# Kernel optimization log

Hardware: AMD Instinct MI355X
Metric: run time of the kernel (lower is better)

The kernel has to match this reference:

```python
"""Two-layer hybrid decoder trunk (interleaved + parallel token mixers, adaLN conditioning).

Layer 0 (even): one combined input projection -> [pool channels | q | k | v | SiLU gate];
  mixer A = causal multi-scale pooling (windows 2/4/8/16 over 4 channel groups, pool - identity,
  per-group linear map, per-channel scale), mixer B = strictly causal stick-breaking attention
  (16 heads x 64, no softmax, no positional encoding, swept in 128-query blocks). Branch outputs are
  concatenated, multiplied by SiLU(gate) and sent through one output projection.
Layer 1 (odd): mixer C = short gated convolution y = B * conv3(C * h), times SiLU(gate), output projection.
Every layer: x <- x + (1 + g_c) * Mixer(RMSNorm(x) * (1 + s_c) + m_c), where (m_c, s_c, g_c) come from the
per-sequence conditioning vector c. Final RMSNorm.

Inputs: x (BATCH, SEQ, D_MODEL) float32, c (BATCH, D_MODEL) float32, plus parameters.
Output: (BATCH, SEQ, D_MODEL).
"""
import jax, jax.numpy as jnp
from jax import lax
import numpy as np

D_MODEL = 1024
BATCH = 8
SEQ = 4096
DEPTH = 2

EXPAND = 2
D_INNER = EXPAND * D_MODEL
D_POOL = D_INNER // 2
D_SB = D_INNER - D_POOL
POOL_WINDOWS = (2, 4, 8, 16)
N_POOL_GROUPS = len(POOL_WINDOWS)
POOL_GROUP = D_POOL // N_POOL_GROUPS
SB_HEAD_DIM = 64
SB_HEADS = D_SB // SB_HEAD_DIM
SB_BLOCK = 128
CONV_WIDTH = 3
D_CONV = D_INNER
D_IN_EVEN = D_POOL + 3 * D_SB + D_INNER
D_IN_ODD = 3 * D_CONV + D_INNER
N_EVEN = (DEPTH + 1) // 2
N_ODD = DEPTH // 2
EPS = 1e-6


def rmsnorm(x, g):
    xf = x.astype(jnp.float32)
    y = xf * lax.rsqrt(jnp.mean(xf * xf, axis=-1, keepdims=True) + EPS)
    return (y * g.astype(jnp.float32)).astype(x.dtype)


def adaln_params(c, w, b):
    m = jax.nn.silu(c) @ w + b
    shift, scale, gate = jnp.split(m, 3, axis=-1)
    return shift[:, None, :], scale[:, None, :], gate[:, None, :]


def pool_mixer(u, w_grp, scale):
    bsz, s, _ = u.shape
    uf = u.astype(jnp.float32)
    cs = jnp.cumsum(uf, axis=1)
    pos = jnp.arange(s, dtype=jnp.float32)
    outs = []
    for gi, w in enumerate(POOL_WINDOWS):
        sl = slice(gi * POOL_GROUP, (gi + 1) * POOL_GROUP)
        cg = cs[..., sl]
        prev = jnp.pad(cg, ((0, 0), (w, 0), (0, 0)))[:, :s]
        count = jnp.minimum(pos + 1.0, float(w))[None, :, None]
        outs.append((cg - prev) / count - uf[..., sl])
    p = jnp.stack(outs, axis=2).astype(u.dtype)
    y = jnp.einsum('bsgc,gcd->bsgd', p, w_grp).reshape(bsz, s, D_POOL)
    return y * scale


def stick_breaking_attention(q, k, v):
    bsz, s, _, _ = q.shape
    qh, kh, vh = (jnp.swapaxes(t, 1, 2) for t in (q, k, v))
    inv_sqrt = 1.0 / np.sqrt(SB_HEAD_DIM).astype(np.float32)
    outs = []
    for blk in range(s // SB_BLOCK):
        q0 = blk * SB_BLOCK
        end = q0 + SB_BLOCK
        qb = qh[:, :, q0:end]
        kb = kh[:, :, :end]
        vb = vh[:, :, :end]
        z = jnp.einsum('bhqd,bhkd->bhqk', qb, kb).astype(jnp.float32) * inv_sqrt
        q_pos = jnp.arange(q0, end)[:, None]
        k_pos = jnp.arange(end)[None, :]
        causal = k_pos < q_pos
        log_fail = jnp.where(causal, -jax.nn.softplus(z), 0.0)
        after = lax.cumsum(log_fail, axis=3, reverse=True) - log_fail
        a = jnp.where(causal, jnp.exp(jax.nn.log_sigmoid(z) + after), 0.0)
        outs.append(jnp.einsum('bhqk,bhkd->bhqd', a.astype(vb.dtype), vb))
    o = jnp.concatenate(outs, axis=2)
    return jnp.swapaxes(o, 1, 2).reshape(bsz, s, SB_HEADS * SB_HEAD_DIM)


def even_mixer(h, w_in, pool_w, pool_scale, w_out):
    bsz, s, _ = h.shape
    proj = h @ w_in
    u_pool, q, k, v, gate = jnp.split(
        proj, [D_POOL, D_POOL + D_SB, D_POOL + 2 * D_SB, D_POOL + 3 * D_SB], axis=-1)
    y_pool = pool_mixer(u_pool, pool_w, pool_scale)
    shp = (bsz, s, SB_HEADS, SB_HEAD_DIM)
    y_sb = stick_breaking_attention(q.reshape(shp), k.reshape(shp), v.reshape(shp))
    y = jnp.concatenate([y_pool, y_sb], axis=-1) * jax.nn.silu(gate)
    return y @ w_out


def odd_mixer(h, w_in, conv_w, conv_b, w_out):
    s = h.shape[1]
    proj = h @ w_in
    gb, gc, u, gate = jnp.split(proj, [D_CONV, 2 * D_CONV, 3 * D_CONV], axis=-1)
    u = gc * u
    up = jnp.pad(u, ((0, 0), (CONV_WIDTH - 1, 0), (0, 0)))
    conv = conv_b + sum(up[:, j:j + s] * conv_w[j] for j in range(CONV_WIDTH))
    y = gb * conv * jax.nn.silu(gate)
    return y @ w_out


def setup_inputs(seed: int = 0) -> dict:
    key = jax.random.key(seed)
    ks = jax.random.split(key, 16)
    f32 = jnp.float32
    D = D_MODEL
    nrm = lambda k, shp, sc: jax.random.normal(k, shp, f32) * sc
    return {
        "x": nrm(ks[0], (BATCH, SEQ, D), 1.0),
        "c": nrm(ks[1], (BATCH, D), 1.0),
        "norm_g": 1.0 + nrm(ks[2], (DEPTH, D), 0.02),
        "ada_w": nrm(ks[3], (DEPTH, D, 3 * D), 0.1 * D ** -0.5),
        "ada_b": nrm(ks[4], (DEPTH, 3 * D), 0.01),
        "even_w_in": nrm(ks[5], (N_EVEN, D, D_IN_EVEN), D ** -0.5),
        "pool_w": nrm(ks[6], (N_EVEN, N_POOL_GROUPS, POOL_GROUP, POOL_GROUP), POOL_GROUP ** -0.5),
        "pool_scale": 1.0 + nrm(ks[7], (N_EVEN, D_POOL), 0.02),
        "even_w_out": nrm(ks[8], (N_EVEN, D_INNER, D), D_INNER ** -0.5),
        "odd_w_in": nrm(ks[9], (N_ODD, D, D_IN_ODD), D ** -0.5),
        "conv_w": nrm(ks[10], (N_ODD, CONV_WIDTH, D_CONV), CONV_WIDTH ** -0.5),
        "conv_b": nrm(ks[11], (N_ODD, D_CONV), 0.01),
        "odd_w_out": nrm(ks[12], (N_ODD, D_INNER, D), D_INNER ** -0.5),
        "final_g": 1.0 + nrm(ks[13], (D,), 0.02),
    }


def reference(x, c, norm_g, ada_w, ada_b, even_w_in, pool_w, pool_scale, even_w_out,
              odd_w_in, conv_w, conv_b, odd_w_out, final_g):
    for i in range(DEPTH):
        shift, scale, gate = adaln_params(c, ada_w[i], ada_b[i])
        h = rmsnorm(x, norm_g[i]) * (1.0 + scale) + shift
        j = i // 2
        if i % 2 == 0:
            y = even_mixer(h, even_w_in[j], pool_w[j], pool_scale[j], even_w_out[j])
        else:
            y = odd_mixer(h, odd_w_in[j], conv_w[j], conv_b[j], odd_w_out[j])
        x = x + ((1.0 + gate) * y).astype(x.dtype)
    return rmsnorm(x, final_g)
```

## Files before the change

### kernel.hip

```cpp
#include <hip/hip_runtime.h>
#include <hip/hip_cooperative_groups.h>
#include <cstdio>
#include <cstdint>
namespace pg8 {
#define PG8_LAS __attribute__((address_space(3)))
typedef unsigned short bf16_t;
typedef short bf16x8 __attribute__((ext_vector_type(8)));
typedef float f32x4 __attribute__((ext_vector_type(4)));
typedef unsigned u32x4 __attribute__((ext_vector_type(4)));
constexpr int BM = 256, BK = 64, HALF = 128, HTB = HALF * BK * 2  , STAGE_BYTES = 8 * HTB, NXCD = 8, WGM = 8;

__host__ __device__ __forceinline__ int lds_byte(int r, int c) { const int st = (r >> 4) * 2 + (c >> 5), rr = r & 15, cc = c & 31, ob = rr * 64 + cc * 2; return st * 1024 + (ob ^ (((ob >> 9) & 1) << 5)); }
__host__ __device__ __forceinline__ void stage_rc(int b, int& R, int& C) { const int st = b / 1024, sb = b % 1024, swz = sb ^ (((sb >> 9) & 1) << 5); R = (st >> 1) * 16 + swz / 64; C = (st & 1) * 32 + (swz % 64) / 2; }
__host__ __device__ __forceinline__ int perm32(int rho) { const int n = rho >> 4, i = rho & 15; return 8 * (i >> 2) + 4 * n + (i & 3); }

struct Unit { int pm, pn; };
struct Gemm { const bf16_t* A; const bf16_t* Bt; int M, N, K; };

struct StaticOrder {
    int nM, nN, nwg, G, c;
    __host__ __device__ void init(int M, int N, int G_, int c_) { nM = M / BM; nN = N / BM; nwg = nM * nN; G = G_; c = c_; }
    __host__ __device__ bool next(int i, Unit& u) const {
        const long L = (long)i * G + c; if (L >= nwg) return false;
        int wgid = (int)L; { const int q = nwg / NXCD, r = nwg % NXCD, xcd = wgid % NXCD, off = wgid / NXCD; wgid = (xcd < r ? xcd * (q + 1) : r * (q + 1) + (xcd - r) * q) + off; }
// ... 43 lines not shown
    bf16x8 At[4][2], B0[2][2], B1[2][2];
    const char* cA = (const char*)g.A + (size_t)cur.pm * tstep; const char* cB = (const char*)g.Bt + (size_t)cur.pn * tstep;
    S.a_ready(cur);
    if constexpr (SP2) {
        PG8_STAGE(PG8_SB(0, 0), cB, voffB); PG8_STAGE(PG8_SB(0, 1), cB + hstep, voffB); PG8_STAGE(PG8_SA(0, 0), cA, voffA); PG8_STAGE(PG8_SA(0, 1), cA + hstep, voffA);
        if (wr == 1) PG8_BAR;
        PG8_WAIT_V(2); PG8_BAR;
        PG8_STAGE(PG8_SB(1, 0), cB + kstep, voffB); PG8_STAGE(PG8_SA(1, 0), cA + kstep, voffA); PG8_STAGE(PG8_SB(1, 1), cB + hstep + kstep, voffB);
        PG8_WAIT_V(6); PG8_BAR;
    } else {
        PG8_STAGE(PG8_SB(0, 0), cB, voffB); PG8_STAGE(PG8_SA(0, 0), cA, voffA); PG8_STAGE(PG8_SB(0, 1), cB + hstep, voffB); PG8_STAGE(PG8_SA(0, 1), cA + hstep, voffA);
        if (wr == 1) PG8_BAR;
        PG8_WAIT_V(4); PG8_BAR;
        PG8_STAGE(PG8_SB(1, 0), cB + kstep, voffB); PG8_STAGE(PG8_SA(1, 0), cA + kstep, voffA); PG8_STAGE(PG8_SB(1, 1), cB + hstep + kstep, voffB);
        PG8_WAIT_V(6); PG8_BAR;
    }
    for (;;) {
        const bool has_next = S.next(ui + 1, nxt);
        const char* nA = has_next ? (const char*)g.A + (size_t)nxt.pm * tstep : cA; const char* nB = has_next ? (const char*)g.Bt + (size_t)nxt.pn * tstep : cB;
        for (int t = 0; t < nt; t += 2) {
            const bool last = (t == nt - 2);
            const char* a1 = cA + (size_t)(t + 1) * kstep;
            const char* a2 = last ? nA : cA + (size_t)(t + 2) * kstep; const char* b2 = last ? nB : cB + (size_t)(t + 2) * kstep;
            const char* a3 = a2 + kstep; const char* b3 = b2 + kstep;
            if (last && has_next) S.a_ready(nxt);
            if constexpr (SP2) {
            PG8_LDB(B0, 0, 0); PG8_LDB(B1, 0, 1); PG8_SCHED; PG8_LDA(At, 0, 0); PG8_STAGE(PG8_SA(1, 1), a1 + hstep, voffA);
            PG8_WAIT_V(8); PG8_WAIT_L(0); PG8_BAR; PG8_MMA(0, 0, At, B0); PG8_MMA(0, 1, At, B1); PG8_BAR; PG8_SCHED;
            PG8_LDA(At, 0, 1); PG8_STAGE(PG8_SB(0, 0), b2, voffB); PG8_STAGE(PG8_SB(0, 1), b2 + hstep, voffB); PG8_STAGE(PG8_SA(0, 0), a2, voffA);
            PG8_WAIT_V(8); PG8_WAIT_L(0); PG8_BAR; PG8_MMA(1, 0, At, B0); PG8_MMA(1, 1, At, B1); PG8_BAR; PG8_SCHED;
            PG8_LDB(B0, 1, 0); PG8_LDB(B1, 1, 1); PG8_SCHED; PG8_LDA(At, 1, 0); PG8_STAGE(PG8_SA(0, 1), a2 + hstep, voffA);
            PG8_WAIT_V(8); PG8_WAIT_L(0); PG8_BAR; PG8_MMA(0, 0, At, B0); PG8_MMA(0, 1, At, B1); PG8_BAR; PG8_SCHED;
            PG8_LDA(At, 1, 1); PG8_STAGE(PG8_SB(1, 0), b3, voffB); PG8_STAGE(PG8_SB(1, 1), b3 + hstep, voffB); PG8_STAGE(PG8_SA(1, 0), a3, voffA);
            PG8_WAIT_V(8); PG8_WAIT_L(0); PG8_BAR; PG8_MMA(1, 0, At, B0); PG8_MMA(1, 1, At, B1); PG8_BAR; PG8_SCHED;
            } else {
            PG8_LDB(B0, 0, 0); PG8_SCHED; PG8_LDA(At, 0, 0); PG8_STAGE(PG8_SA(1, 1), a1 + hstep, voffA);
            PG8_WAIT_L(8); PG8_BAR; PG8_WAIT_L(0); PG8_MMA(0, 0, At, B0); PG8_BAR; PG8_SCHED;
            PG8_LDB(B1, 0, 1); PG8_STAGE(PG8_SB(0, 0), b2, voffB);
            PG8_BAR; PG8_WAIT_L(0); PG8_MMA(0, 1, At, B1); PG8_BAR;
            PG8_LDA(At, 0, 1); PG8_STAGE(PG8_SA(0, 0), a2, voffA);
            PG8_BAR; PG8_WAIT_L(0); PG8_MMA(1, 0, At, B0); PG8_BAR; PG8_SCHED;
            PG8_STAGE(PG8_SB(0, 1), b2 + hstep, voffB);
            PG8_WAIT_V(6); PG8_BAR; PG8_MMA(1, 1, At, B1); PG8_BAR;
            PG8_LDB(B0, 1, 0); PG8_SCHED; PG8_LDA(At, 1, 0); PG8_STAGE(PG8_SA(0, 1), a2 + hstep, voffA);
            PG8_WAIT_L(8); PG8_BAR; PG8_WAIT_L(0); PG8_MMA(0, 0, At, B0); PG8_BAR; PG8_SCHED;
            PG8_LDB(B1, 1, 1); PG8_STAGE(PG8_SB(1, 0), b3, voffB);
            PG8_BAR; PG8_WAIT_L(0); PG8_MMA(0, 1, At, B1); PG8_BAR;
            PG8_LDA(At, 1, 1); PG8_STAGE(PG8_SA(1, 0), a3, voffA);
            PG8_BAR; PG8_WAIT_L(0); PG8_MMA(1, 0, At, B0); PG8_BAR; PG8_SCHED;
            PG8_STAGE(PG8_SB(1, 1), b3 + hstep, voffB);
            PG8_WAIT_V(6); PG8_BAR; PG8_MMA(1, 1, At, B1); PG8_BAR;
            }
        }
        if constexpr (ALIGN_EPI) { if (wr == 0) PG8_BAR; }
        if constexpr (!Epi::AFTER_DRAIN) { E(acc, cur, wr, wc, fr, fq); S.done(cur); }
        if (!has_next) break;
#pragma unroll
        for (int a = 0; a < 2; ++a)
#pragma unroll
            for (int b = 0; b < 2; ++b)
#pragma unroll
                for (int m = 0; m < 4; ++m)
#pragma unroll
                    for (int n = 0; n < 2; ++n) acc[a][b][m][n] = (f32x4){0.f, 0.f, 0.f, 0.f};
        cur = nxt; cA = nA; cB = nB; ++ui;
        if constexpr (ALIGN_EPI) { if (wr == 1) PG8_BAR; }
    }
    PG8_WAIT_V(0);
    if constexpr (!ALIGN_EPI) { if (wr == 0) PG8_BAR; }
    PG8_BAR;
    if constexpr (Epi::AFTER_DRAIN) { E.fused(acc, cur, wr, wc, fr, fq, lds, wid, lane); S.done(cur); }
#undef PG8_SA
#undef PG8_SB
#undef PG8_STAGE
#undef PG8_LDA
#undef PG8_LDB
#undef PG8_MMA
#undef PG8_WAIT_V
#undef PG8_WAIT_L
#undef PG8_BAR
#undef PG8_SCHED
}
}

namespace cg = cooperative_groups;
namespace mk {
using pg8::bf16_t; using pg8::bf16x8; using pg8::f32x4; using pg8::u32x4; using pg8::Unit; using pg8::Gemm;
typedef float f32x16 __attribute__((ext_vector_type(16)));
typedef float f32x2 __attribute__((ext_vector_type(2)));
typedef unsigned u32x2 __attribute__((ext_vector_type(2)));
typedef __bf16 bf16x2_t __attribute__((ext_vector_type(2)));

constexpr int D = 1024, NB = 8, S = 4096, M = NB * S, NT = 512;
constexpr float EPS = 1e-6f, LOG2E = 1.4426950408889634f, QSCALE = 0.125f * 1.4426950408889634f;
constexpr size_t MiB = 1ull << 20;
constexpr size_t WS_MOD = 0;
constexpr size_t WS_W0A = 256 * 1024;
constexpr size_t WS_WV  = WS_W0A + 10 * MiB;
constexpr size_t WS_WO0 = WS_WV + 2 * MiB;
constexpr size_t WS_WP  = WS_WO0 + 4 * MiB;
constexpr size_t WS_W1  = WS_WP + MiB / 2;
constexpr size_t WS_WO1 = WS_W1 + 16 * MiB;
constexpr size_t WS_H   = WS_WO1 + 4 * MiB;
constexpr size_t WS_BIG = WS_H + 64 * MiB;
constexpr size_t WS_U = WS_BIG, WS_Q = WS_BIG + 64 * MiB, WS_K = WS_BIG + 128 * MiB, WS_VT = WS_BIG + 192 * MiB, WS_G = WS_BIG + 256 * MiB;
constexpr size_t WS_UP = WS_BIG, WS_G1 = WS_BIG + 128 * MiB;
constexpr size_t WS_END = WS_BIG + 384 * MiB;

struct Args { const float* in[14]; float* out; unsigned char* ws; int ph_lo, ph_hi; };

#define MK_DI __device__ __forceinline__
MK_DI unsigned pk(float lo, float hi) { f32x2 v = {lo, hi}; return __builtin_bit_cast(unsigned, __builtin_convertvector(v, bf16x2_t)); }
MK_DI float bflo(unsigned w) { return __uint_as_float(w << 16); }
MK_DI float bfhi(unsigned w) { return __uint_as_float(w & 0xffff0000u); }
MK_DI float silu_f(float v) { return v * __builtin_amdgcn_rcpf(1.0f + __builtin_amdgcn_exp2f(-v * LOG2E)); }
MK_DI void unpack8(const u32x4 w, float (&f)[8]) { f[0] = bflo(w.x); f[1] = bfhi(w.x); f[2] = bflo(w.y); f[3] = bfhi(w.y); f[4] = bflo(w.z); f[5] = bfhi(w.z); f[6] = bflo(w.w); f[7] = bfhi(w.w); }
MK_DI u32x4 pack8(const float (&f)[8]) { u32x4 w; w.x = pk(f[0], f[1]); w.y = pk(f[2], f[3]); w.z = pk(f[4], f[5]); w.w = pk(f[6], f[7]); return w; }

MK_DI void p0_adaln(const float* c, const float* ada_w, const float* ada_b, float* mod, float* sm) {
    const int tid = threadIdx.x;
    for (int blk = blockIdx.x; blk < 192; blk += gridDim.x) {
        for (int i = tid; i < 8192; i += NT) sm[i] = silu_f(c[i]);
        __syncthreads();
        const int col = tid & 31, ks = tid >> 5;
        const int gcn = blk * 32 + col, l = gcn / 3072, n = gcn % 3072;
        float acc[8];
#pragma unroll
        for (int b = 0; b < 8; ++b) acc[b] = 0.f;
        const float* w = ada_w + (size_t)l * 1024 * 3072 + n;
        for (int kk = 0; kk < 64; ++kk) {
            const int k = ks + 16 * kk; const float wv = w[(size_t)k * 3072];
#pragma unroll
            for (int b = 0; b < 8; ++b) acc[b] += sm[b * 1024 + k] * wv;
        }
        float* red = sm + 8192;
#pragma unroll
        for (int b = 0; b < 8; ++b) red[(ks * 32 + col) * 8 + b] = acc[b];
        __syncthreads();
        if (tid < 256) {
            const int cc = tid & 31, b = tid >> 5; float s = 0.f;
            for (int k2 = 0; k2 < 16; ++k2) s += red[(k2 * 32 + cc) * 8 + b];
            const int g2 = blk * 32 + cc, l2 = g2 / 3072, n2 = g2 % 3072;
            mod[(l2 * 8 + b) * 3072 + n2] = s + ada_b[l2 * 3072 + n2];
        }
        __syncthreads();
    }
}

MK_DI void p0_transpose(const Args& a, float* sm) {
    const int tid = threadIdx.x;
    unsigned char* ws = a.ws;
    for (int t = blockIdx.x; t < 4672; t += gridDim.x) {
        const float* src; bf16_t* dst; int ld, K, tn, tk, mode;
        if (t < 1280)      { src = a.in[5];  ld = 6144; K = 1024; tn = t >> 4; tk = t & 15; mode = 0; dst = (bf16_t*)(ws + WS_W0A); }
        else if (t < 1536) { const int u = t - 1280; src = a.in[5] + 3072; ld = 6144; K = 1024; tn = u >> 4; tk = u & 15; mode = 1; dst = (bf16_t*)(ws + WS_WV); }
        else if (t < 2048) { const int u = t - 1536; src = a.in[8];  ld = 1024; K = 2048; tn = u >> 5; tk = u & 31; mode = 1; dst = (bf16_t*)(ws + WS_WO0); }
        else if (t < 2112) { const int u = t - 2048, g = u >> 4, r = u & 15; src = a.in[6] + g * 65536; ld = 256; K = 256; tn = r >> 2; tk = r & 3; mode = 1; dst = (bf16_t*)(ws + WS_WP) + g * 65536; }
        else if (t < 4160) { const int u = t - 2112; src = a.in[9];  ld = 8192; K = 1024; tn = u >> 4; tk = u & 15; mode = 2; dst = (bf16_t*)(ws + WS_W1); }
        else               { const int u = t - 4160; src = a.in[12]; ld = 1024; K = 2048; tn = u >> 5; tk = u & 31; mode = 1; dst = (bf16_t*)(ws + WS_WO1); }
        const int nn = tid & 63, n1 = tn * 64 + nn, kr = tid >> 6;
        int col;
        if (mode == 0) col = n1 < 3072 ? n1 : n1 + 1024;
        else if (mode == 1) col = n1;
        else { const int pn = n1 >> 8, bj = (n1 >> 7) & 1, wc = (n1 >> 5) & 3, n = (n1 >> 4) & 1, fq = (n1 >> 2) & 3, j = n1 & 3; col = (2 * bj + n) * 2048 + 64 * pn + 16 * wc + 4 * fq + j; }
        const float* sp = src + (size_t)(tk * 64 + kr) * ld + col;
#pragma unroll
        for (int e = 0; e < 8; ++e) sm[nn * 65 + kr + 8 * e] = sp[(size_t)(8 * e) * ld];
        __syncthreads();
        const int wn = tid >> 3, kc = (tid & 7) * 8;
        float f[8];
#pragma unroll
        for (int i = 0; i < 8; ++i) f[i] = sm[wn * 65 + kc + i];
        *(u32x4*)(dst + (size_t)(tn * 64 + wn) * K + tk * 64 + kc) = pack8(f);
        __syncthreads();
    }
}

MK_DI float wave_sum(float v) {
#pragma unroll
    for (int off = 32; off >= 1; off >>= 1) v += __shfl_xor(v, off);
    return v;
}
MK_DI void p_norm_mod(const float* xin, const float* g, const float* modl, bf16_t* H) {
    const int tid = threadIdx.x, lane = tid & 63, wid = tid >> 6;
    for (int row = blockIdx.x * 8 + wid; row < M; row += gridDim.x * 8) {
        const float* xr = xin + (size_t)row * D + 4 * lane;
        f32x4 v[4];
#pragma unroll
        for (int j = 0; j < 4; ++j) v[j] = *(const f32x4*)(xr + 256 * j);
        float ss = 0.f;
#pragma unroll
        for (int j = 0; j < 4; ++j) ss += v[j].x * v[j].x + v[j].y * v[j].y + v[j].z * v[j].z + v[j].w * v[j].w;
        ss = wave_sum(ss);
        const float rstd = rsqrtf(ss * (1.0f / 1024.0f) + EPS);
        const float* mb = modl + (row >> 12) * 3072 + 4 * lane;
#pragma unroll
        for (int j = 0; j < 4; ++j) {
            const f32x4 gv = *(const f32x4*)(g + 4 * lane + 256 * j), sh = *(const f32x4*)(mb + 256 * j), sc = *(const f32x4*)(mb + 1024 + 256 * j);
            const f32x4 hh = (v[j] * rstd) * gv * (sc + 1.0f) + sh;
            u32x2 w; w.x = pk(hh.x, hh.y); w.y = pk(hh.z, hh.w);
            *(u32x2*)(H + (size_t)row * D + 4 * lane + 256 * j) = w;
        }
    }
}
MK_DI void p_final_norm(float* xo, const float* g) {
    const int tid = threadIdx.x, lane = tid & 63, wid = tid >> 6;
    for (int row = blockIdx.x * 8 + wid; row < M; row += gridDim.x * 8) {
        float* xr = xo + (size_t)row * D + 4 * lane;
        f32x4 v[4];
#pragma unroll
        for (int j = 0; j < 4; ++j) v[j] = *(const f32x4*)(xr + 256 * j);
        float ss = 0.f;
#pragma unroll
        for (int j = 0; j < 4; ++j) ss += v[j].x * v[j].x + v[j].y * v[j].y + v[j].z * v[j].z + v[j].w * v[j].w;
        ss = wave_sum(ss);
        const float rstd = rsqrtf(ss * (1.0f / 1024.0f) + EPS);
#pragma unroll
        for (int j = 0; j < 4; ++j) { const f32x4 gv = *(const f32x4*)(g + 4 * lane + 256 * j); *(f32x4*)(xr + 256 * j) = (v[j] * rstd) * gv; }
    }
}

struct EpiProj0 {
    static constexpr bool PERM = true, AFTER_DRAIN = false;
    bf16_t *U, *Q, *Kh, *G;
    MK_DI void operator()(const f32x4 (&acc)[2][2][4][2], const Unit& u, int wr, int wc, int fr, int fq) const {
        const int reg = u.pn >> 2, row0 = u.pm * 256 + wr * 64 + fr, cb = u.pn * 256 + wc * 32 + 8 * fq;
#pragma unroll
        for (int ai = 0; ai < 2; ++ai)
#pragma unroll
            for (int m = 0; m < 4; ++m) {
                const int row = row0 + ai * 128 + m * 16;
#pragma unroll
                for (int bj = 0; bj < 2; ++bj) {
                    const int c = cb + bj * 128; f32x4 v0 = acc[ai][bj][m][0], v1 = acc[ai][bj][m][1]; bf16_t* ptr;
                    if (reg == 0) ptr = U + (size_t)row * 1024 + c;
                    else if (reg == 1) { v0 *= QSCALE; v1 *= QSCALE; ptr = Q + (size_t)row * 1024 + (c - 1024); }
                    else if (reg == 2) { const int cc = c - 2048; ptr = Kh + ((size_t)((row >> 12) * 16 + (cc >> 6)) * 4096 + (row & 4095)) * 64 + (cc & 63); }
                    else { v0.x = silu_f(v0.x); v0.y = silu_f(v0.y); v0.z = silu_f(v0.z); v0.w = silu_f(v0.w); v1.x = silu_f(v1.x); v1.y = silu_f(v1.y); v1.z = silu_f(v1.z); v1.w = silu_f(v1.w);
                           ptr = G + (size_t)row * 2048 + (c - 3072); }
                    u32x4 w; w.x = pk(v0.x, v0.y); w.y = pk(v0.z, v0.w); w.z = pk(v1.x, v1.y); w.w = pk(v1.z, v1.w);
                    *(u32x4*)ptr = w;
                }
            }
    }
};
struct EpiVt {
    static constexpr bool PERM = true, AFTER_DRAIN = false;
    bf16_t* Vt;
    MK_DI void operator()(const f32x4 (&acc)[2][2][4][2], const Unit& u, int wr, int wc, int fr, int fq) const {
        const int row0 = u.pm * 256 + wr * 64 + fr, cb = u.pn * 256 + wc * 32 + 8 * fq;
#pragma unroll
        for (int ai = 0; ai < 2; ++ai)
#pragma unroll
            for (int m = 0; m < 4; ++m) {
                const int row = row0 + ai * 128 + m * 16;
#pragma unroll
                for (int bj = 0; bj < 2; ++bj) {
                    const f32x4 v0 = acc[ai][bj][m][0], v1 = acc[ai][bj][m][1];
                    u32x4 w; w.x = pk(v0.x, v0.y); w.y = pk(v0.z, v0.w); w.z = pk(v1.x, v1.y); w.w = pk(v1.z, v1.w);
                    *(u32x4*)(Vt + (size_t)row * 32768 + cb + bj * 128) = w;
                }
            }
    }
};
struct EpiRes {
    static constexpr bool PERM = false, AFTER_DRAIN = false;
    const float* res; float* out; const float* gate;
    MK_DI void operator()(const f32x4 (&acc)[2][2][4][2], const Unit& u, int wr, int wc, int fr, int fq) const {
        const int row0 = u.pm * 256 + wr * 64 + fr, col0 = u.pn * 256 + wc * 32 + 4 * fq, b = (u.pm * 256) >> 12;
        f32x4 gv[2][2];
#pragma unroll
        for (int bj = 0; bj < 2; ++bj)
#pragma unroll
            for (int n = 0; n < 2; ++n) gv[bj][n] = *(const f32x4*)(gate + b * 3072 + col0 + bj * 128 + n * 16) + 1.0f;
#pragma unroll
        for (int ai = 0; ai < 2; ++ai)
#pragma unroll
            for (int m = 0; m < 4; ++m) {
                const size_t off = (size_t)(row0 + ai * 128 + m * 16) * 1024 + col0;
#pragma unroll
                for (int bj = 0; bj < 2; ++bj)
#pragma unroll
                    for (int n = 0; n < 2; ++n) { const size_t o = off + bj * 128 + n * 16; const f32x4 r = *(const f32x4*)(res + o); *(f32x4*)(out + o) = r + gv[bj][n] * acc[ai][bj][m][n]; }
            }
    }
};
struct EpiGate {
    static constexpr bool PERM = false, AFTER_DRAIN = false;
    bf16_t *UP, *G1;
    MK_DI void operator()(const f32x4 (&acc)[2][2][4][2], const Unit& u, int wr, int wc, int fr, int fq) const {
        const int row0 = u.pm * 256 + wr * 64 + fr, ch0 = u.pn * 64 + wc * 16 + 4 * fq;
#pragma unroll
        for (int ai = 0; ai < 2; ++ai)
#pragma unroll
            for (int m = 0; m < 4; ++m) {
                const size_t off = (size_t)(row0 + ai * 128 + m * 16) * 2048 + ch0;
                const f32x4 gb = acc[ai][0][m][0], gc = acc[ai][0][m][1], uu = acc[ai][1][m][0], gt = acc[ai][1][m][1];
                const f32x4 up = gc * uu;
                f32x4 gg; gg.x = gb.x * silu_f(gt.x); gg.y = gb.y * silu_f(gt.y); gg.z = gb.z * silu_f(gt.z); gg.w = gb.w * silu_f(gt.w);
                u32x2 w0, w1; w0.x = pk(up.x, up.y); w0.y = pk(up.z, up.w); w1.x = pk(gg.x, gg.y); w1.y = pk(gg.z, gg.w);
                *(u32x2*)(UP + off) = w0; *(u32x2*)(G1 + off) = w1;
            }
    }
};
struct EpiPool {
    static constexpr bool PERM = true, AFTER_DRAIN = false;
    bf16_t* G; const float* pscale;
    MK_DI void operator()(const f32x4 (&acc)[2][2][4][2], const Unit& u, int wr, int wc, int fr, int fq) const {
        const int row0 = (u.pm & 127) * 256 + wr * 64 + fr, cb = u.pn * 256 + wc * 32 + 8 * fq;
        f32x4 ps[2][2];
#pragma unroll
        for (int bj = 0; bj < 2; ++bj) { ps[bj][0] = *(const f32x4*)(pscale + cb + bj * 128); ps[bj][1] = *(const f32x4*)(pscale + cb + bj * 128 + 4); }
#pragma unroll
        for (int ai = 0; ai < 2; ++ai)
#pragma unroll
            for (int m = 0; m < 4; ++m) {
                const int row = row0 + ai * 128 + m * 16;
#pragma unroll
                for (int bj = 0; bj < 2; ++bj) {
                    bf16_t* ptr = G + (size_t)row * 2048 + cb + bj * 128;
                    const u32x4 gw = *(const u32x4*)ptr;
                    const f32x4 v0 = acc[ai][bj][m][0] * ps[bj][0], v1 = acc[ai][bj][m][1] * ps[bj][1];
                    u32x4 w; w.x = pk(v0.x * bflo(gw.x), v0.y * bfhi(gw.x)); w.y = pk(v0.z * bflo(gw.y), v0.w * bfhi(gw.y));
                    w.z = pk(v1.x * bflo(gw.z), v1.y * bfhi(gw.z)); w.w = pk(v1.z * bflo(gw.w), v1.w * bfhi(gw.w));
                    *(u32x4*)ptr = w;
                }
            }
    }
};
struct PoolSched {
    int G, c;
    __device__ bool next(int i, Unit& u) const { const int L = i * G + c; if (L >= 512) return false; u.pm = L; u.pn = L >> 7; return true; }
    MK_DI void a_ready(const Unit&) const {}
    MK_DI void done(const Unit&) const {}
};

MK_DI void p_pool_prep(const bf16_t* U, bf16_t* P) {
    for (int item = blockIdx.x * NT + threadIdx.x; item < 1024 * 128; item += gridDim.x * NT) {
        const int chunk = item & 127, tb = item >> 7, g = chunk >> 5, w = 2 << g, t0 = tb * 32, pos0 = t0 & 4095;
        const bf16_t* up = U + (size_t)t0 * 1024 + chunk * 8;
        bf16_t* pp = P + ((size_t)g * 32768 + t0) * 256 + (chunk & 31) * 8;
        float s[8];
#pragma unroll
        for (int i = 0; i < 8; ++i) s[i] = 0.f;
        for (int i = 1; i < w; ++i) if (pos0 - i >= 0) { float f[8]; unpack8(*(const u32x4*)(up - (ptrdiff_t)i * 1024), f);
#pragma unroll
            for (int e = 0; e < 8; ++e) s[e] += f[e]; }
        for (int tt = 0; tt < 32; ++tt) {
            float cur[8], p[8]; unpack8(*(const u32x4*)(up + (size_t)tt * 1024), cur);
            const int cnt = (pos0 + tt + 1) < w ? (pos0 + tt + 1) : w; const float inv = 1.0f / (float)cnt;
#pragma unroll
            for (int e = 0; e < 8; ++e) { s[e] += cur[e]; p[e] = s[e] * inv - cur[e]; }
            *(u32x4*)(pp + (size_t)tt * 256) = pack8(p);
            const int old = tt - (w - 1);
            if (pos0 + old >= 0) { float f[8]; unpack8(*(const u32x4*)(up + (ptrdiff_t)old * 1024), f);
#pragma unroll
                for (int e = 0; e < 8; ++e) s[e] -= f[e]; }
        }
    }
}

#define MK_MFMA32(a, b, c) __builtin_amdgcn_mfma_f32_32x32x16_bf16((a), (b), (c), 0, 0, 0)
MK_DI void p_attn(const bf16_t* Q, const bf16_t* Kh, const bf16_t* Vt, bf16_t* G) {
    const int tid = threadIdx.x, lane = tid & 63, wid = tid >> 6, r = lane & 31, h = lane >> 5;
    const int pr = (r & 0x13) | ((r & 4) << 1) | ((r & 8) >> 1);
    for (int unit = blockIdx.x * 8 + wid; unit < 16384; unit += gridDim.x * 8) {
        const int qb = unit & 127, head = (unit >> 7) & 15, b = unit >> 11, q0 = qb * 32;
        const bf16_t* qp = Q + (size_t)(b * 4096 + q0 + r) * 1024 + head * 64 + 8 * h;
        bf16x8 qf[4];
#pragma unroll
        for (int kk = 0; kk < 4; ++kk) qf[kk] = *(const bf16x8*)(qp + 16 * kk);
        const bf16_t* kbase = Kh + ((size_t)(b * 16 + head) * 4096 + pr) * 64 + 8 * h;
        const bf16_t* vbase = Vt + (size_t)(head * 64 + r) * 32768 + b * 4096 + 8 * h;
        f32x16 o0, o1;
#pragma unroll
        for (int i = 0; i < 16; ++i) { o0[i] = 0.f; o1[i] = 0.f; }
        float carry = 1.0f;
        bf16x8 kf[4], vf[4];
#pragma unroll
        for (int kk = 0; kk < 4; ++kk) kf[kk] = *(const bf16x8*)(kbase + (size_t)q0 * 64 + 16 * kk);
#pragma unroll
        for (int i = 0; i < 4; ++i) vf[i] = *(const bf16x8*)(vbase + (size_t)(i >> 1) * 32 * 32768 + q0 + 16 * (i & 1));
        int k0 = q0;
        for (;;) {
            const int k1 = k0 - 32, kl = k1 < 0 ? 0 : k1;
            bf16x8 kn[4], vn[4];
#pragma unroll
            for (int kk = 0; kk < 4; ++kk) kn[kk] = *(const bf16x8*)(kbase + (size_t)kl * 64 + 16 * kk);
#pragma unroll
            for (int i = 0; i < 4; ++i) vn[i] = *(const bf16x8*)(vbase + (size_t)(i >> 1) * 32 * 32768 + kl + 16 * (i & 1));
            f32x16 z;
#pragma unroll
            for (int i = 0; i < 16; ++i) z[i] = 0.f;
#pragma unroll
            for (int kk = 0; kk < 4; ++kk) z = MK_MFMA32(kf[kk], qf[kk], z);
            const bool diag = (k0 == q0);
            float ez[16], cf[16];
#pragma unroll
            for (int i = 0; i < 16; ++i) {
                const int krel = 16 * (i >> 3) + 8 * h + (i & 7);
                float zz = fminf(z[i], 100.0f);
                if (diag && krel >= r) zz = -__builtin_inff();
                ez[i] = __builtin_amdgcn_exp2f(zz);
                cf[i] = __builtin_amdgcn_rcpf(1.0f + ez[i]);
            }
#pragma unroll
            for (int i = 6; i >= 0; --i) { cf[i] *= cf[i + 1]; cf[i + 8] *= cf[i + 9]; }
            const float plo = cf[0], phi = cf[8];
            const float plo_p = __shfl_xor(plo, 32), phi_p = __shfl_xor(phi, 32);
            const float pre_hi = carry * (h == 0 ? phi_p : 1.0f);
            const float pre_lo = carry * (phi * phi_p) * (h == 0 ? plo_p : 1.0f);
            carry = carry * (plo * plo_p) * (phi * phi_p);
            float a[16];
#pragma unroll
            for (int i = 0; i < 8; ++i) { a[i] = (ez[i] * cf[i]) * pre_lo; a[i + 8] = (ez[i + 8] * cf[i + 8]) * pre_hi; }
            u32x4 w0, w1;
            w0.x = pk(a[0], a[1]); w0.y = pk(a[2], a[3]); w0.z = pk(a[4], a[5]); w0.w = pk(a[6], a[7]);
            w1.x = pk(a[8], a[9]); w1.y = pk(a[10], a[11]); w1.z = pk(a[12], a[13]); w1.w = pk(a[14], a[15]);
            const bf16x8 p0 = __builtin_bit_cast(bf16x8, w0), p1 = __builtin_bit_cast(bf16x8, w1);
            o0 = MK_MFMA32(vf[0], p0, o0); o0 = MK_MFMA32(vf[1], p1, o0);
            o1 = MK_MFMA32(vf[2], p0, o1); o1 = MK_MFMA32(vf[3], p1, o1);
            if (k1 < 0) break;
            if (__all(carry < 1e-37f)) break;
#pragma unroll
            for (int i = 0; i < 4; ++i) { kf[i] = kn[i]; vf[i] = vn[i]; }
            k0 = k1;
        }
        bf16_t* gp = G + (size_t)(b * 4096 + q0 + r) * 2048 + 1024 + head * 64 + 4 * h;
#pragma unroll
        for (int g4 = 0; g4 < 4; ++g4) {
            { u32x2* p = (u32x2*)(gp + 8 * g4); const u32x2 gw = *p; u32x2 w;
              w.x = pk(o0[4 * g4] * bflo(gw.x), o0[4 * g4 + 1] * bfhi(gw.x)); w.y = pk(o0[4 * g4 + 2] * bflo(gw.y), o0[4 * g4 + 3] * bfhi(gw.y)); *p = w; }
            { u32x2* p = (u32x2*)(gp + 32 + 8 * g4); const u32x2 gw = *p; u32x2 w;
              w.x = pk(o1[4 * g4] * bflo(gw.x), o1[4 * g4 + 1] * bfhi(gw.x)); w.y = pk(o1[4 * g4 + 2] * bflo(gw.y), o1[4 * g4 + 3] * bfhi(gw.y)); *p = w; }
        }
    }
}

MK_DI void p_conv(const bf16_t* UP, bf16_t* G1, const float* cw, const float* cbias) {
    for (int item = blockIdx.x * NT + threadIdx.x; item < 2048 * 256; item += gridDim.x * NT) {
        const int chunk = item & 255, tb = item >> 8, t0 = tb * 16, pos0 = t0 & 4095, c0 = chunk * 8;
        float w0[8], w1[8], w2[8], bb[8], um2[8], um1[8];
#pragma unroll
        for (int e = 0; e < 8; ++e) { w0[e] = cw[c0 + e]; w1[e] = cw[2048 + c0 + e]; w2[e] = cw[4096 + c0 + e]; bb[e] = cbias[c0 + e]; um2[e] = 0.f; um1[e] = 0.f; }
        const bf16_t* up = UP + (size_t)t0 * 2048 + c0; bf16_t* gp = G1 + (size_t)t0 * 2048 + c0;
        if (pos0 != 0) { unpack8(*(const u32x4*)(up - 4096), um2); unpack8(*(const u32x4*)(up - 2048), um1); }
        for (int tt = 0; tt < 16; ++tt) {
            float cur[8], gg[8], y[8];
            unpack8(*(const u32x4*)(up + (size_t)tt * 2048), cur); unpack8(*(const u32x4*)(gp + (size_t)tt * 2048), gg);
#pragma unroll
            for (int e = 0; e < 8; ++e) { y[e] = gg[e] * (bb[e] + w0[e] * um2[e] + w1[e] * um1[e] + w2[e] * cur[e]); um2[e] = um1[e]; um1[e] = cur[e]; }
            *(u32x4*)(gp + (size_t)tt * 2048) = pack8(y);
        }
    }
}

template <class Epi> MK_DI void run_gemm(PG8_LAS unsigned char* lds, const bf16_t* A, const bf16_t* Bt, int Mr, int Nc, int K, const Epi& E) {
    Gemm g; g.A = A; g.Bt = Bt; g.M = Mr; g.N = Nc; g.K = K;
    pg8::StaticOrder so; so.init(Mr, Nc, (int)gridDim.x, (int)blockIdx.x);
    pg8::gemm_phase<Epi, pg8::StaticOrder, true, true>(lds, g, so, E);
}

__global__ void __launch_bounds__(512, 2) mk_fwd(Args a) {
    extern __shared__ __attribute__((aligned(16))) unsigned char smem[];
    cg::grid_group grid = cg::this_grid();
    PG8_LAS unsigned char* lds = (PG8_LAS unsigned char*)smem;
    float* smf = (float*)smem;
    unsigned char* ws = a.ws;
    const int lo = a.ph_lo, hi = a.ph_hi;
    float* mod = (float*)(ws + WS_MOD);
    bf16_t* H = (bf16_t*)(ws + WS_H);
    bf16_t *U = (bf16_t*)(ws + WS_U), *Q = (bf16_t*)(ws + WS_Q), *Kh = (bf16_t*)(ws + WS_K), *Vt = (bf16_t*)(ws + WS_VT), *G = (bf16_t*)(ws + WS_G);
    bf16_t *UP = (bf16_t*)(ws + WS_UP), *G1 = (bf16_t*)(ws + WS_G1);
#define MK_IN(k) (lo <= (k) && (k) < hi)
#define MK_SEAM(k) do { if (MK_IN(k) && MK_IN((k) + 1)) grid.sync(); } while (0)
    if (MK_IN(0)) { p0_adaln(a.in[1], a.in[3], a.in[4], mod, smf); p0_transpose(a, smf); }
    MK_SEAM(0);
    if (MK_IN(1)) p_norm_mod(a.in[0], a.in[2], mod, H);
    MK_SEAM(1);
    if (MK_IN(2)) {
        EpiProj0 e0; e0.U = U; e0.Q = Q; e0.Kh = Kh; e0.G = G;
        run_gemm(lds, H, (const bf16_t*)(ws + WS_W0A), M, 5120, 1024, e0);
        EpiVt e1; e1.Vt = Vt;
        run_gemm(lds, (const bf16_t*)(ws + WS_WV), H, 1024, M, 1024, e1);
    }
    MK_SEAM(2);
    if (MK_IN(3)) { p_attn(Q, Kh, Vt, G); p_pool_prep(U, H); }
    MK_SEAM(3);
    if (MK_IN(4)) {
        EpiPool e; e.G = G; e.pscale = a.in[7];
        Gemm g; g.A = H; g.Bt = (const bf16_t*)(ws + WS_WP); g.M = 4 * M; g.N = 1024; g.K = 256;
        PoolSched ps; ps.G = (int)gridDim.x; ps.c = (int)blockIdx.x;
        pg8::gemm_phase<EpiPool, PoolSched, true, true>(lds, g, ps, e);
    }
    MK_SEAM(4);
    if (MK_IN(5)) { EpiRes e; e.res = a.in[0]; e.out = a.out; e.gate = mod + 2048; run_gemm(lds, G, (const bf16_t*)(ws + WS_WO0), M, 1024, 2048, e); }
    MK_SEAM(5);
    if (MK_IN(6)) p_norm_mod(a.out, a.in[2] + 1024, mod + 8 * 3072, H);
    MK_SEAM(6);
    if (MK_IN(7)) { EpiGate e; e.UP = UP; e.G1 = G1; run_gemm(lds, H, (const bf16_t*)(ws + WS_W1), M, 8192, 1024, e); }
    MK_SEAM(7);
    if (MK_IN(8)) p_conv(UP, G1, a.in[10], a.in[11]);
    MK_SEAM(8);
    if (MK_IN(9)) { EpiRes e; e.res = a.out; e.out = a.out; e.gate = mod + 8 * 3072 + 2048; run_gemm(lds, G1, (const bf16_t*)(ws + WS_WO1), M, 1024, 2048, e); }
    MK_SEAM(9);
    if (MK_IN(10)) p_final_norm(a.out, a.in[13]);
}
}

#ifndef MK_ONE_LAUNCH
#define MK_ONE_LAUNCH 1
#endif
constexpr int MK_LDS_BYTES = 131072;
extern "C" void kernel_launch(void* const* d_in, const int* in_sizes, int n_in, void* d_out, int out_size, void* d_ws, size_t ws_size, hipStream_t stream) {
    static int grid = 0;
    if (grid == 0) {
        if (n_in != 14 || out_size != mk::M * mk::D || ws_size < mk::WS_END) { fprintf(stderr, "kernel_launch: unexpected shapes (n_in %d, out %d, ws %zu < %zu)\n", n_in, out_size, ws_size, (size_t)mk::WS_END); grid = -1; return; }
        int dev = 0, cus = 0, per_cu = 0;
        if (hipGetDevice(&dev) != hipSuccess || hipDeviceGetAttribute(&cus, hipDeviceAttributeMultiprocessorCount, dev) != hipSuccess) { grid = -1; return; }
        if (hipFuncSetAttribute((const void*)mk::mk_fwd, hipFuncAttributeMaxDynamicSharedMemorySize, MK_LDS_BYTES) != hipSuccess) { fprintf(stderr, "kernel_launch: hipFuncSetAttribute failed\n"); grid = -1; return; }
        if (hipOccupancyMaxActiveBlocksPerMultiprocessor(&per_cu, (const void*)mk::mk_fwd, 512, MK_LDS_BYTES) != hipSuccess || per_cu < 1) { per_cu = 1; (void)hipGetLastError(); }
        grid = cus;
    }
    if (grid < 0) return;
    mk::Args a{};
    for (int i = 0; i < 14; ++i) a.in[i] = (const float*)d_in[i];
    a.out = (float*)d_out; a.ws = (unsigned char*)d_ws;
#if MK_ONE_LAUNCH
    a.ph_lo = 0; a.ph_hi = 11;
    void* args[] = {&a};
    hipError_t e = hipLaunchCooperativeKernel((const void*)mk::mk_fwd, dim3(grid), dim3(512), args, MK_LDS_BYTES, stream);
    if (e != hipSuccess) fprintf(stderr, "kernel_launch: cooperative launch failed: %s (grid %d)\n", hipGetErrorString(e), grid);
#else
    for (int ph = 0; ph < 11; ++ph) { a.ph_lo = ph; a.ph_hi = ph + 1; hipLaunchKernelGGL(mk::mk_fwd, dim3(grid), dim3(512), MK_LDS_BYTES, stream, a); }
#endif
}
```

Baseline: 1.885 ms.

## Replace grid sync with hierarchical per-XCD barrier and deepen load prefetching

Swaps cooperative grid.sync between phases for a custom two-level barrier: blocks first count up per XCD, then one leader per XCD syncs globally. Spin loops have a timeout. The barrier words are zeroed by a memset before each launch. The same change also batches weight loads in the adaLN matvec, switches the weight transpose to 256-wide K tiles, processes two rows per wave in the norm passes, and prefetches K/V two blocks ahead in the attention sweep. These aim to cut barrier latency and hide memory latency, at the cost of more registers, an extra memset launch, and a barrier that depends on reading the hardware XCC id.

```diff
diff --git a/kernel.hip b/kernel.hip
--- a/kernel.hip
+++ b/kernel.hip
@@ -149,6 +149,74 @@
 #undef PG8_SCHED
 }
 }
+#define XB_TMO      128
+#define XB_XCNT(j)  (256  + 64 * (j))
+#define XB_XSUB(j)  (1280 + 64 * (j))
+#define XB_XGEN(j)  (2304 + 64 * (j))
+#define XB_TOP      3328
+#define XB_TOPGEN   3392
+#define XCD_BAR_WORDS 3456
+#define XB_SPIN_CAP (1u << 18)
+#define LAS __attribute__((address_space(3)))
+
+__device__ __forceinline__ unsigned xb_ld(unsigned* p)              { return __hip_atomic_load(p, __ATOMIC_RELAXED, __HIP_MEMORY_SCOPE_AGENT); }
+__device__ __forceinline__ unsigned xb_add(unsigned* p, unsigned v) { return __hip_atomic_fetch_add(p, v, __ATOMIC_RELAXED, __HIP_MEMORY_SCOPE_AGENT); }
+__device__ __forceinline__ unsigned xb_xcc_id() { return (unsigned)__builtin_amdgcn_s_getreg((3 << 11) | 20) & 0xFu; }
+#define XB_SPIN(cond, bar) do { unsigned _sp = 0; while (cond) { __builtin_amdgcn_s_sleep(1); \
+    if ((++_sp & 255u) == 0u) { if (xb_ld(&(bar)[XB_TMO])) break; if (_sp > XB_SPIN_CAP) { atomicAdd(&(bar)[XB_TMO], 1u); break; } } } } while (0)
+
+struct XcdBarrier {
+    unsigned* bar; unsigned x;
+    volatile LAS unsigned* st;
+};
+
+__device__ __forceinline__ XcdBarrier xcd_barrier_post(unsigned* bar, volatile LAS unsigned* st) {
+    XcdBarrier b; b.bar = bar; b.x = xb_xcc_id(); b.st = st;
+    if (threadIdx.x == 0) (void)xb_add(&bar[XB_XCNT(b.x)], 1u);
+    return b;
+}
+__device__ __forceinline__ void xcd_barrier_complete(unsigned* bar, unsigned x, unsigned& nloc, unsigned& nx) {
+    const unsigned G = gridDim.x * gridDim.y * gridDim.z;
+    unsigned sum, cnt, mine, sp = 0u;
+    for (;;) {
+        sum = 0u; cnt = 0u; mine = 0u;
+#pragma unroll
+        for (unsigned j = 0; j < 16; ++j) { const unsigned c = xb_ld(&bar[XB_XCNT(j)]); sum += c; cnt += (c > 0u) ? 1u : 0u; mine = (j == x) ? c : mine; }
+        if (sum == G) break;
+        __builtin_amdgcn_s_sleep(1);
+        if ((++sp & 255u) == 0u) { if (xb_ld(&bar[XB_TMO])) break; if (sp > XB_SPIN_CAP) { atomicAdd(&bar[XB_TMO], 1u); break; } }
+    }
+    nloc = mine > 0u ? mine : 1u; nx = cnt > 0u ? cnt : 1u;
+}
+
+__device__ __forceinline__ void xcd_barrier(const XcdBarrier& b) {
+    asm volatile("s_waitcnt vmcnt(0)" ::: "memory");
+    __syncthreads();
+    if (threadIdx.x == 0) {
+        unsigned* bar = b.bar;
+        __builtin_amdgcn_s_waitcnt(0);
+        unsigned nloc = b.st[0], nx = b.st[1];
+        if (nloc == 0u) { xcd_barrier_complete(bar, b.x, nloc, nx); b.st[0] = nloc; b.st[1] = nx; }
+        const unsigned old = xb_add(&bar[XB_XSUB(b.x)], 1u);
+        const unsigned gen = old / nloc;
+        if (old + 1u == (gen + 1u) * nloc) {
+            __builtin_amdgcn_fence(__ATOMIC_RELEASE, "agent");
+            asm volatile("s_waitcnt vmcnt(0)" ::: "memory");
+            const unsigned og = xb_add(&bar[XB_TOP], 1u);
+            const unsigned tg = og / nx;
+            if (og + 1u == (tg + 1u) * nx) xb_add(&bar[XB_TOPGEN], 1u);
+            else XB_SPIN(xb_ld(&bar[XB_TOPGEN]) == tg, bar);
+            __builtin_amdgcn_fence(__ATOMIC_ACQUIRE, "agent");
+            xb_add(&bar[XB_XGEN(b.x)], 1u);
+            asm volatile("s_waitcnt vmcnt(0)" ::: "memory");
+        } else {
+            XB_SPIN(xb_ld(&bar[XB_XGEN(b.x)]) == gen, bar);
+            __builtin_amdgcn_fence(__ATOMIC_ACQUIRE, "agent");
+            asm volatile("s_waitcnt vmcnt(0)" ::: "memory");
+        }
+    }
+    __syncthreads();
+}
 
 namespace cg = cooperative_groups;
 namespace mk {
@@ -162,6 +230,7 @@
 constexpr float EPS = 1e-6f, LOG2E = 1.4426950408889634f, QSCALE = 0.125f * 1.4426950408889634f;
 constexpr size_t MiB = 1ull << 20;
 constexpr size_t WS_MOD = 0;
+constexpr size_t WS_BAR = 200704;
 constexpr size_t WS_W0A = 256 * 1024;
 constexpr size_t WS_WV  = WS_W0A + 10 * MiB;
 constexpr size_t WS_WO0 = WS_WV + 2 * MiB;
@@ -195,10 +264,16 @@
 #pragma unroll
         for (int b = 0; b < 8; ++b) acc[b] = 0.f;
         const float* w = ada_w + (size_t)l * 1024 * 3072 + n;
-        for (int kk = 0; kk < 64; ++kk) {
-            const int k = ks + 16 * kk; const float wv = w[(size_t)k * 3072];
-#pragma unroll
-            for (int b = 0; b < 8; ++b) acc[b] += sm[b * 1024 + k] * wv;
+        for (int kk0 = 0; kk0 < 64; kk0 += 16) {
+            float wv[16];
+#pragma unroll
+            for (int u = 0; u < 16; ++u) wv[u] = w[(size_t)(ks + 16 * (kk0 + u)) * 3072];
+#pragma unroll
+            for (int u = 0; u < 16; ++u) {
+                const int k = ks + 16 * (kk0 + u);
+#pragma unroll
+                for (int b = 0; b < 8; ++b) acc[b] += sm[b * 1024 + k] * wv[u];
+            }
         }
         float* red = sm + 8192;
 #pragma unroll
@@ -217,28 +292,34 @@
 MK_DI void p0_transpose(const Args& a, float* sm) {
     const int tid = threadIdx.x;
     unsigned char* ws = a.ws;
-    for (int t = blockIdx.x; t < 4672; t += gridDim.x) {
+    for (int t = blockIdx.x; t < 1168; t += gridDim.x) {
         const float* src; bf16_t* dst; int ld, K, tn, tk, mode;
-        if (t < 1280)      { src = a.in[5];  ld = 6144; K = 1024; tn = t >> 4; tk = t & 15; mode = 0; dst = (bf16_t*)(ws + WS_W0A); }
-        else if (t < 1536) { const int u = t - 1280; src = a.in[5] + 3072; ld = 6144; K = 1024; tn = u >> 4; tk = u & 15; mode = 1; dst = (bf16_t*)(ws + WS_WV); }
-        else if (t < 2048) { const int u = t - 1536; src = a.in[8];  ld = 1024; K = 2048; tn = u >> 5; tk = u & 31; mode = 1; dst = (bf16_t*)(ws + WS_WO0); }
-        else if (t < 2112) { const int u = t - 2048, g = u >> 4, r = u & 15; src = a.in[6] + g * 65536; ld = 256; K = 256; tn = r >> 2; tk = r & 3; mode = 1; dst = (bf16_t*)(ws + WS_WP) + g * 65536; }
-        else if (t < 4160) { const int u = t - 2112; src = a.in[9];  ld = 8192; K = 1024; tn = u >> 4; tk = u & 15; mode = 2; dst = (bf16_t*)(ws + WS_W1); }
-        else               { const int u = t - 4160; src = a.in[12]; ld = 1024; K = 2048; tn = u >> 5; tk = u & 31; mode = 1; dst = (bf16_t*)(ws + WS_WO1); }
+        if (t < 320)       { src = a.in[5];  ld = 6144; K = 1024; tn = t >> 2; tk = t & 3; mode = 0; dst = (bf16_t*)(ws + WS_W0A); }
+        else if (t < 384)  { const int u = t - 320; src = a.in[5] + 3072; ld = 6144; K = 1024; tn = u >> 2; tk = u & 3; mode = 1; dst = (bf16_t*)(ws + WS_WV); }
+        else if (t < 512)  { const int u = t - 384; src = a.in[8];  ld = 1024; K = 2048; tn = u >> 3; tk = u & 7; mode = 1; dst = (bf16_t*)(ws + WS_WO0); }
+        else if (t < 528)  { const int u = t - 512, g = u >> 2; src = a.in[6] + g * 65536; ld = 256; K = 256; tn = u & 3; tk = 0; mode = 1; dst = (bf16_t*)(ws + WS_WP) + g * 65536; }
+        else if (t < 1040) { const int u = t - 528; src = a.in[9];  ld = 8192; K = 1024; tn = u >> 2; tk = u & 3; mode = 2; dst = (bf16_t*)(ws + WS_W1); }
+        else               { const int u = t - 1040; src = a.in[12]; ld = 1024; K = 2048; tn = u >> 3; tk = u & 7; mode = 1; dst = (bf16_t*)(ws + WS_WO1); }
         const int nn = tid & 63, n1 = tn * 64 + nn, kr = tid >> 6;
         int col;
         if (mode == 0) col = n1 < 3072 ? n1 : n1 + 1024;
         else if (mode == 1) col = n1;
         else { const int pn = n1 >> 8, bj = (n1 >> 7) & 1, wc = (n1 >> 5) & 3, n = (n1 >> 4) & 1, fq = (n1 >> 2) & 3, j = n1 & 3; col = (2 * bj + n) * 2048 + 64 * pn + 16 * wc + 4 * fq + j; }
-        const float* sp = src + (size_t)(tk * 64 + kr) * ld + col;
-#pragma unroll
-        for (int e = 0; e < 8; ++e) sm[nn * 65 + kr + 8 * e] = sp[(size_t)(8 * e) * ld];
+        const float* sp = src + (size_t)(tk * 256 + kr) * ld + col;
+        float v[32];
+#pragma unroll
+        for (int e = 0; e < 32; ++e) v[e] = sp[(size_t)(8 * e) * ld];
+#pragma unroll
+        for (int e = 0; e < 32; ++e) sm[nn * 257 + kr + 8 * e] = v[e];
         __syncthreads();
-        const int wn = tid >> 3, kc = (tid & 7) * 8;
-        float f[8];
-#pragma unroll
-        for (int i = 0; i < 8; ++i) f[i] = sm[wn * 65 + kc + i];
-        *(u32x4*)(dst + (size_t)(tn * 64 + wn) * K + tk * 64 + kc) = pack8(f);
+#pragma unroll
+        for (int i = 0; i < 4; ++i) {
+            const int p = tid + 512 * i, wn = p & 63, kc = (p >> 6) * 8;
+            float f[8];
+#pragma unroll
+            for (int j = 0; j < 8; ++j) f[j] = sm[wn * 257 + kc + j];
+            *(u32x4*)(dst + (size_t)(tn * 64 + wn) * K + tk * 256 + kc) = pack8(f);
+        }
         __syncthreads();
     }
 }
@@ -249,41 +330,57 @@
     return v;
 }
 MK_DI void p_norm_mod(const float* xin, const float* g, const float* modl, bf16_t* H) {
-    const int tid = threadIdx.x, lane = tid & 63, wid = tid >> 6;
-    for (int row = blockIdx.x * 8 + wid; row < M; row += gridDim.x * 8) {
-        const float* xr = xin + (size_t)row * D + 4 * lane;
-        f32x4 v[4];
-#pragma unroll
-        for (int j = 0; j < 4; ++j) v[j] = *(const f32x4*)(xr + 256 * j);
-        float ss = 0.f;
-#pragma unroll
-        for (int j = 0; j < 4; ++j) ss += v[j].x * v[j].x + v[j].y * v[j].y + v[j].z * v[j].z + v[j].w * v[j].w;
-        ss = wave_sum(ss);
-        const float rstd = rsqrtf(ss * (1.0f / 1024.0f) + EPS);
-        const float* mb = modl + (row >> 12) * 3072 + 4 * lane;
-#pragma unroll
-        for (int j = 0; j < 4; ++j) {
-            const f32x4 gv = *(const f32x4*)(g + 4 * lane + 256 * j), sh = *(const f32x4*)(mb + 256 * j), sc = *(const f32x4*)(mb + 1024 + 256 * j);
-            const f32x4 hh = (v[j] * rstd) * gv * (sc + 1.0f) + sh;
-            u32x2 w; w.x = pk(hh.x, hh.y); w.y = pk(hh.z, hh.w);
-            *(u32x2*)(H + (size_t)row * D + 4 * lane + 256 * j) = w;
+    const int tid = threadIdx.x, lane = tid & 63, wid = tid >> 6, stride = gridDim.x * 8;
+    for (int rowa = blockIdx.x * 8 + wid; rowa < M; rowa += 2 * stride) {
+        const bool ok1 = rowa + stride < M;
+        int rows[2]; rows[0] = rowa; rows[1] = ok1 ? rowa + stride : rowa;
+        f32x4 v[2][4];
+#pragma unroll
+        for (int q = 0; q < 2; ++q)
+#pragma unroll
+            for (int j = 0; j < 4; ++j) v[q][j] = *(const f32x4*)(xin + (size_t)rows[q] * D + 4 * lane + 256 * j);
+#pragma unroll
+        for (int q = 0; q < 2; ++q) {
+            float ss = 0.f;
+#pragma unroll
+            for (int j = 0; j < 4; ++j) ss += v[q][j].x * v[q][j].x + v[q][j].y * v[q][j].y + v[q][j].z * v[q][j].z + v[q][j].w * v[q][j].w;
+            ss = wave_sum(ss);
+            const float rstd = rsqrtf(ss * (1.0f / 1024.0f) + EPS);
+            const float* mb = modl + (rows[q] >> 12) * 3072 + 4 * lane;
+            if (q == 0 || ok1) {
+#pragma unroll
+                for (int j = 0; j < 4; ++j) {
+                    const f32x4 gv = *(const f32x4*)(g + 4 * lane + 256 * j), sh = *(const f32x4*)(mb + 256 * j), sc = *(const f32x4*)(mb + 1024 + 256 * j);
+                    const f32x4 hh = (v[q][j] * rstd) * gv * (sc + 1.0f) + sh;
+                    u32x2 w; w.x = pk(hh.x, hh.y); w.y = pk(hh.z, hh.w);
+                    *(u32x2*)(H + (size_t)rows[q] * D + 4 * lane + 256 * j) = w;
+                }
+            }
         }
     }
 }
 MK_DI void p_final_norm(float* xo, const float* g) {
-    const int tid = threadIdx.x, lane = tid & 63, wid = tid >> 6;
-    for (int row = blockIdx.x * 8 + wid; row < M; row += gridDim.x * 8) {
-        float* xr = xo + (size_t)row * D + 4 * lane;
-        f32x4 v[4];
-#pragma unroll
-        for (int j = 0; j < 4; ++j) v[j] = *(const f32x4*)(xr + 256 * j);
-        float ss = 0.f;
-#pragma unroll
-        for (int j = 0; j < 4; ++j) ss += v[j].x * v[j].x + v[j].y * v[j].y + v[j].z * v[j].z + v[j].w * v[j].w;
-        ss = wave_sum(ss);
-        const float rstd = rsqrtf(ss * (1.0f / 1024.0f) + EPS);
-#pragma unroll
-        for (int j = 0; j < 4; ++j) { const f32x4 gv = *(const f32x4*)(g + 4 * lane + 256 * j); *(f32x4*)(xr + 256 * j) = (v[j] * rstd) * gv; }
+    const int tid = threadIdx.x, lane = tid & 63, wid = tid >> 6, stride = gridDim.x * 8;
+    for (int rowa = blockIdx.x * 8 + wid; rowa < M; rowa += 2 * stride) {
+        const bool ok1 = rowa + stride < M;
+        int rows[2]; rows[0] = rowa; rows[1] = ok1 ? rowa + stride : rowa;
+        f32x4 v[2][4];
+#pragma unroll
+        for (int q = 0; q < 2; ++q)
+#pragma unroll
+            for (int j = 0; j < 4; ++j) v[q][j] = *(const f32x4*)(xo + (size_t)rows[q] * D + 4 * lane + 256 * j);
+#pragma unroll
+        for (int q = 0; q < 2; ++q) {
+            float ss = 0.f;
+#pragma unroll
+            for (int j = 0; j < 4; ++j) ss += v[q][j].x * v[q][j].x + v[q][j].y * v[q][j].y + v[q][j].z * v[q][j].z + v[q][j].w * v[q][j].w;
+            ss = wave_sum(ss);
+            const float rstd = rsqrtf(ss * (1.0f / 1024.0f) + EPS);
+            if (q == 0 || ok1) {
+#pragma unroll
+                for (int j = 0; j < 4; ++j) { const f32x4 gv = *(const f32x4*)(g + 4 * lane + 256 * j); *(f32x4*)(xo + (size_t)rows[q] * D + 4 * lane + 256 * j) = (v[q][j] * rstd) * gv; }
+            }
+        }
     }
 }
 
@@ -443,14 +540,19 @@
 #pragma unroll
         for (int i = 0; i < 16; ++i) { o0[i] = 0.f; o1[i] = 0.f; }
         float carry = 1.0f;
-        bf16x8 kf[4], vf[4];
+        bf16x8 kf[4], vf[4], kf1[4], vf1[4];
 #pragma unroll
         for (int kk = 0; kk < 4; ++kk) kf[kk] = *(const bf16x8*)(kbase + (size_t)q0 * 64 + 16 * kk);
 #pragma unroll
         for (int i = 0; i < 4; ++i) vf[i] = *(const bf16x8*)(vbase + (size_t)(i >> 1) * 32 * 32768 + q0 + 16 * (i & 1));
+        { const int kl1 = q0 >= 32 ? q0 - 32 : 0;
+#pragma unroll
+          for (int kk = 0; kk < 4; ++kk) kf1[kk] = *(const bf16x8*)(kbase + (size_t)kl1 * 64 + 16 * kk);
+#pragma unroll
+          for (int i = 0; i < 4; ++i) vf1[i] = *(const bf16x8*)(vbase + (size_t)(i >> 1) * 32 * 32768 + kl1 + 16 * (i & 1)); }
         int k0 = q0;
         for (;;) {
-            const int k1 = k0 - 32, kl = k1 < 0 ? 0 : k1;
+            const int k1 = k0 - 32, k2 = k0 - 64, kl = k2 < 0 ? 0 : k2;
             bf16x8 kn[4], vn[4];
 #pragma unroll
             for (int kk = 0; kk < 4; ++kk) kn[kk] = *(const bf16x8*)(kbase + (size_t)kl * 64 + 16 * kk);
@@ -490,7 +592,7 @@
             if (k1 < 0) break;
             if (__all(carry < 1e-37f)) break;
 #pragma unroll
-            for (int i = 0; i < 4; ++i) { kf[i] = kn[i]; vf[i] = vn[i]; }
+            for (int i = 0; i < 4; ++i) { kf[i] = kf1[i]; vf[i] = vf1[i]; kf1[i] = kn[i]; vf1[i] = vn[i]; }
             k0 = k1;
         }
         bf16_t* gp = G + (size_t)(b * 4096 + q0 + r) * 2048 + 1024 + head * 64 + 4 * h;
@@ -540,7 +642,12 @@
     bf16_t *U = (bf16_t*)(ws + WS_U), *Q = (bf16_t*)(ws + WS_Q), *Kh = (bf16_t*)(ws + WS_K), *Vt = (bf16_t*)(ws + WS_VT), *G = (bf16_t*)(ws + WS_G);
     bf16_t *UP = (bf16_t*)(ws + WS_UP), *G1 = (bf16_t*)(ws + WS_G1);
 #define MK_IN(k) (lo <= (k) && (k) < hi)
-#define MK_SEAM(k) do { if (MK_IN(k) && MK_IN((k) + 1)) grid.sync(); } while (0)
+    volatile LAS unsigned* xst = (volatile LAS unsigned*)(lds + 131072);
+    if (threadIdx.x < 4) xst[threadIdx.x] = 0u;
+    __syncthreads();
+    XcdBarrier xbar = xcd_barrier_post((unsigned*)(ws + WS_BAR), xst);
+    if (lo < 0) grid.sync();
+#define MK_SEAM(k) do { if (MK_IN(k) && MK_IN((k) + 1)) xcd_barrier(xbar); } while (0)
     if (MK_IN(0)) { p0_adaln(a.in[1], a.in[3], a.in[4], mod, smf); p0_transpose(a, smf); }
     MK_SEAM(0);
     if (MK_IN(1)) p_norm_mod(a.in[0], a.in[2], mod, H);
@@ -578,7 +685,7 @@
 #ifndef MK_ONE_LAUNCH
 #define MK_ONE_LAUNCH 1
 #endif
-constexpr int MK_LDS_BYTES = 131072;
+constexpr int MK_LDS_BYTES = 131072 + 16;
 extern "C" void kernel_launch(void* const* d_in, const int* in_sizes, int n_in, void* d_out, int out_size, void* d_ws, size_t ws_size, hipStream_t stream) {
     static int grid = 0;
     if (grid == 0) {
@@ -590,6 +697,7 @@
         grid = cus;
     }
     if (grid < 0) return;
+    if (hipMemsetAsync((char*)d_ws + mk::WS_BAR, 0, XCD_BAR_WORDS * sizeof(unsigned), stream) != hipSuccess) { fprintf(stderr, "kernel_launch: memset of barrier words failed\n"); return; }
     mk::Args a{};
     for (int i = 0; i < 14; ++i) a.in[i] = (const float*)d_in[i];
     a.out = (float*)d_out; a.ws = (unsigned char*)d_ws;
```

Measured after the change: 1.674 ms. 11.2% less time.
